# Performance work log

Hardware: AMD Instinct MI355X
Metric: run time of the kernel (lower is better)

## Reference

```python
import math
import jax
import jax.numpy as jnp
from jax import lax

D_MODEL = 1024
BATCH = 8
SEQ = 2048
DEPTH = 1
DEC_BATCH = 32
DEC_SEQ = 32
PAST_LEN = 4096

CHUNK = 64
HEAD_DIM = 64
N_HEADS_DN = 8
N_HEADS_SB = 8
DN_WIDTH = N_HEADS_DN * HEAD_DIM
SB_WIDTH = N_HEADS_SB * HEAD_DIM
MIX_WIDTH = DN_WIDTH + SB_WIDTH
CONV_K = 4
CONV_DIM = 3 * DN_WIDTH
D_FF = 4 * D_MODEL
PLE_DIM = 256
SB_QBLOCK = 128
SB_SCALE = HEAD_DIM ** -0.5
NORM_EPS = 1e-6
SB_OFFSET = CONV_DIM + DN_WIDTH + 2 * N_HEADS_DN
IN_SPLITS = (CONV_DIM, CONV_DIM + DN_WIDTH, CONV_DIM + DN_WIDTH + N_HEADS_DN, SB_OFFSET,
             SB_OFFSET + SB_WIDTH, SB_OFFSET + 2 * SB_WIDTH)
IN_DIM = SB_OFFSET + 3 * SB_WIDTH


def rmsnorm(x, g):
    xf = x.astype(jnp.float32)
    xf = xf * lax.rsqrt(jnp.mean(xf * xf, axis=-1, keepdims=True) + NORM_EPS)
    return xf.astype(x.dtype) * g


def l2norm(x):
    xf = x.astype(jnp.float32)
    return xf * lax.rsqrt(jnp.sum(xf * xf, axis=-1, keepdims=True) + NORM_EPS)


def causal_conv(x, w, state):
    t = x.shape[1]
    xp = jnp.concatenate([state.astype(x.dtype), x], axis=1)
    y = xp[:, 0:t] * w[0]
    for i in range(1, CONV_K):
        y = y + xp[:, i:i + t] * w[i]
    return y, xp[:, t:]


def to_chunks(a, n, l):
    b, _, h = a.shape[:3]
    a = a.reshape((b, n, l, h) + a.shape[3:])
    return jnp.moveaxis(a, (1, 3), (0, 2))


def gated_delta_rule(q, k, v, g, beta, s0):
    b, t, h, dk = q.shape
    dv = v.shape[-1]
    l = min(CHUNK, t)
    n = t // l
    qc, kc, vc = to_chunks(q, n, l), to_chunks(k, n, l), to_chunks(v, n, l)
    gc, bc = to_chunks(g, n, l), to_chunks(beta, n, l)
    gcum = jnp.cumsum(gc, axis=-1)
    idx = jnp.arange(l)
    causal = idx[:, None] >= idx[None, :]
    strict = idx[:, None] > idx[None, :]
    decay = jnp.exp(jnp.where(causal, gcum[..., :, None] - gcum[..., None, :], -jnp.inf))
    kb = kc * bc[..., None]
    a_mat = jnp.where(strict, jnp.einsum('nbhid,nbhjd->nbhij', kb, kc) * decay, 0.0)
    rhs = jnp.concatenate([vc * bc[..., None], kb * jnp.exp(gcum)[..., None]], axis=-1)
    sol = lax.linalg.triangular_solve(a_mat + jnp.eye(l, dtype=a_mat.dtype), rhs,
                                      left_side=True, lower=True, unit_diagonal=True)
    u, w = sol[..., :dv], sol[..., dv:]
    qk = jnp.where(causal, jnp.einsum('nbhid,nbhjd->nbhij', qc, kc) * decay, 0.0)

    def step(s, xs):
        q_i, k_i, u_i, w_i, g_i, qk_i = xs
        v_new = u_i - jnp.einsum('bhld,bhde->bhle', w_i, s)
        o = (jnp.einsum('bhld,bhde->bhle', q_i * jnp.exp(g_i)[..., None], s)
             + jnp.einsum('bhij,bhje->bhie', qk_i, v_new))
        g_last = g_i[..., -1]
        s = (s * jnp.exp(g_last)[..., None, None]
             + jnp.einsum('bhld,bhle->bhde', k_i * jnp.exp(g_last[..., None] - g_i)[..., None], v_new))
        return s, o

    s_fin, o = lax.scan(step, s0, (qc, kc, u, w, gcum, qk))
    o = jnp.moveaxis(o, (0, 2), (1, 3)).reshape(b, t, h, dv)
    return o, s_fin


def stick_breaking_block(q, k, v, q_pos, k_pos):
    z = jnp.einsum('bqhd,bshd->bhqs', q, k).astype(jnp.float32) * SB_SCALE
    valid = k_pos[None, :] < q_pos[:, None]
    log_keep = jnp.where(valid, jax.nn.log_sigmoid(-z), 0.0)
    log_rest = lax.cumsum(log_keep, axis=3, reverse=True) - log_keep
    a = jnp.where(valid, jnp.exp(jax.nn.log_sigmoid(z) + log_rest), 0.0)
    return jnp.einsum('bhqs,bshd->bqhd', a.astype(v.dtype), v)


def stick_breaking(q, k, v, q_offset):
    b, t, h, d = q.shape
    qb = min(SB_QBLOCK, t)
    nb = t // qb
    k_pos = jnp.arange(k.shape[1])
    q_pos = (q_offset + jnp.arange(t)).reshape(nb, qb)
    q_blocks = jnp.moveaxis(q.reshape(b, nb, qb, h, d), 1, 0)
    o = lax.map(lambda a: stick_breaking_block(a[0], k, v, a[1], k_pos), (q_blocks, q_pos))
    return jnp.moveaxis(o, 0, 1).reshape(b, t, h, d)


def trunk_layer(x, p, conv_state, s0, k_past, v_past, g_mix, w_in, conv_w, a_log, dt_bias,
                g_out_dn, g_q_sb, g_k_sb, w_out, g_mlp, w_up, w_down, g_ple, w_ple_gate, w_ple_proj):
    b, t, _ = x.shape
    f32 = jnp.float32
    u = rmsnorm(x, g_mix)
    proj = u @ w_in
    dn_qkv, dn_z, dn_alpha, dn_beta, sb_q, sb_k, sb_v = jnp.split(proj, IN_SPLITS, axis=-1)

    c, new_conv = causal_conv(dn_qkv, conv_w, conv_state)
    c = jax.nn.silu(c)
    qa, ka, va = jnp.split(c, 3, axis=-1)
    qa = l2norm(qa.reshape(b, t, N_HEADS_DN, HEAD_DIM)) * (HEAD_DIM ** -0.5)
    ka = l2norm(ka.reshape(b, t, N_HEADS_DN, HEAD_DIM))
    va = va.reshape(b, t, N_HEADS_DN, HEAD_DIM).astype(f32)
    g = -jnp.exp(a_log.astype(f32)) * jax.nn.softplus(dn_alpha.astype(f32) + dt_bias.astype(f32))
    beta = jax.nn.sigmoid(dn_beta.astype(f32))
    o_a, s_new = gated_delta_rule(qa, ka, va, g, beta, s0.astype(f32))
    z = dn_z.reshape(b, t, N_HEADS_DN, HEAD_DIM)
    o_a = (rmsnorm(o_a.astype(x.dtype), g_out_dn) * jax.nn.silu(z)).reshape(b, t, DN_WIDTH)

    qb = rmsnorm(sb_q.reshape(b, t, N_HEADS_SB, HEAD_DIM), g_q_sb)
    kb = rmsnorm(sb_k.reshape(b, t, N_HEADS_SB, HEAD_DIM), g_k_sb)
    vb = sb_v.reshape(b, t, N_HEADS_SB, HEAD_DIM)
    k_all = jnp.concatenate([k_past.astype(kb.dtype), kb], axis=1)
    v_all = jnp.concatenate([v_past.astype(vb.dtype), vb], axis=1)
    o_b = stick_breaking(qb, k_all, v_all, k_past.shape[1]).reshape(b, t, SB_WIDTH)

    h = x + jnp.concatenate([o_a, o_b.astype(o_a.dtype)], axis=-1) @ w_out
    h = h + jnp.square(jax.nn.relu(rmsnorm(h, g_mlp) @ w_up)) @ w_down
    h = h + jax.nn.sigmoid(rmsnorm(h, g_ple) @ w_ple_gate) * (p @ w_ple_proj)
    return h, new_conv, s_new, kb, vb


def setup_inputs(seed: int = 0) -> dict:
    key = jax.random.key(seed)
    ks = jax.random.split(key, 32)
    f32 = jnp.float32

    def nrm(k, shape, scale):
        return jax.random.normal(k, shape, f32) * scale

    def gain(k, shape):
        return 1.0 + 0.05 * jax.random.normal(k, shape, f32)

    dt = jnp.exp(jax.random.uniform(ks[20], (DEPTH, N_HEADS_DN), f32, math.log(1e-3), math.log(1e-1)))
    return {
        "x_prompt": nrm(ks[0], (BATCH, SEQ, D_MODEL), 1.0),
        "x_sample": nrm(ks[1], (DEC_BATCH, DEC_SEQ, D_MODEL), 1.0),
        "cache_conv": nrm(ks[2], (DEPTH, DEC_BATCH, CONV_K - 1, CONV_DIM), 1.0),
        "state_delta": nrm(ks[3], (DEPTH, DEC_BATCH, N_HEADS_DN, HEAD_DIM, HEAD_DIM), 0.3),
        "cache_k": nrm(ks[4], (DEPTH, DEC_BATCH, PAST_LEN, N_HEADS_SB, HEAD_DIM), 1.0),
        "cache_v": nrm(ks[5], (DEPTH, DEC_BATCH, PAST_LEN, N_HEADS_SB, HEAD_DIM), 1.0),
        "p_prompt": nrm(ks[6], (DEPTH, BATCH, SEQ, PLE_DIM), 1.0),
        "p_sample": nrm(ks[7], (DEPTH, DEC_BATCH, DEC_SEQ, PLE_DIM), 1.0),
        "g_mix": gain(ks[8], (DEPTH, D_MODEL)),
        "w_in": nrm(ks[9], (DEPTH, D_MODEL, IN_DIM), D_MODEL ** -0.5),
        "conv_w": nrm(ks[10], (DEPTH, CONV_K, CONV_DIM), CONV_K ** -0.5),
        "a_log": jnp.log(jax.random.uniform(ks[11], (DEPTH, N_HEADS_DN), f32, 1.0, 16.0)),
        "dt_bias": dt + jnp.log(-jnp.expm1(-dt)),
        "g_out_dn": gain(ks[12], (DEPTH, HEAD_DIM)),
        "g_q_sb": gain(ks[13], (DEPTH, HEAD_DIM)),
        "g_k_sb": gain(ks[14], (DEPTH, HEAD_DIM)),
        "w_out": nrm(ks[15], (DEPTH, MIX_WIDTH, D_MODEL), MIX_WIDTH ** -0.5),
        "g_mlp": gain(ks[16], (DEPTH, D_MODEL)),
        "w_up": nrm(ks[17], (DEPTH, D_MODEL, D_FF), D_MODEL ** -0.5),
        "w_down": nrm(ks[18], (DEPTH, D_FF, D_MODEL), D_FF ** -0.5),
        "g_ple": gain(ks[19], (DEPTH, D_MODEL)),
        "w_ple_gate": nrm(ks[21], (DEPTH, D_MODEL, D_MODEL), D_MODEL ** -0.5),
        "w_ple_proj": nrm(ks[22], (DEPTH, PLE_DIM, D_MODEL), PLE_DIM ** -0.5),
    }


def reference(x_prompt, x_sample, cache_conv, state_delta, cache_k, cache_v, p_prompt, p_sample,
              g_mix, w_in, conv_w, a_log, dt_bias, g_out_dn, g_q_sb, g_k_sb, w_out, g_mlp, w_up,
              w_down, g_ple, w_ple_gate, w_ple_proj):
    bp = x_prompt.shape[0]
    y_prompt, y_sample = x_prompt, x_sample
    conv_p, delta_p, k_p, v_p = [], [], [], []
    conv_s, delta_s, k_s, v_s = [], [], [], []
    for i in range(DEPTH):
        wts = (g_mix[i], w_in[i], conv_w[i], a_log[i], dt_bias[i], g_out_dn[i], g_q_sb[i], g_k_sb[i],
               w_out[i], g_mlp[i], w_up[i], w_down[i], g_ple[i], w_ple_gate[i], w_ple_proj[i])
        y_prompt, c, s, k, v = trunk_layer(
            y_prompt, p_prompt[i],
            jnp.zeros((bp, CONV_K - 1, CONV_DIM), x_prompt.dtype),
            jnp.zeros((bp, N_HEADS_DN, HEAD_DIM, HEAD_DIM), jnp.float32),
            jnp.zeros((bp, 0, N_HEADS_SB, HEAD_DIM), x_prompt.dtype),
            jnp.zeros((bp, 0, N_HEADS_SB, HEAD_DIM), x_prompt.dtype),
            *wts)
        conv_p.append(c); delta_p.append(s); k_p.append(k); v_p.append(v)
        y_sample, c, s, k, v = trunk_layer(
            y_sample, p_sample[i], cache_conv[i], state_delta[i], cache_k[i], cache_v[i], *wts)
        conv_s.append(c); delta_s.append(s); k_s.append(k); v_s.append(v)
    return (y_prompt, y_sample,
            jnp.stack(conv_p), jnp.stack(delta_p), jnp.stack(k_p), jnp.stack(v_p),
            jnp.stack(conv_s), jnp.stack(delta_s), jnp.stack(k_s), jnp.stack(v_s))
```

## Files before the change

kernel.hip:

```cpp
#include <hip/hip_runtime.h>
#include <hip/hip_cooperative_groups.h>
#include <cstdio>
#include <cstdint>
namespace cg = cooperative_groups;
__device__ __forceinline__ int mk_lane_id() { int l; asm volatile("v_mbcnt_lo_u32_b32 %0, -1, 0\n\tv_mbcnt_hi_u32_b32 %0, -1, %0" : "=v"(l)); return l; }
namespace pg8 {
#define PG8_LAS __attribute__((address_space(3)))
typedef unsigned short bf16_t;
typedef short bf16x8 __attribute__((ext_vector_type(8)));
typedef float f32x4 __attribute__((ext_vector_type(4)));
typedef unsigned u32x4 __attribute__((ext_vector_type(4)));
constexpr int BM = 256, BK = 64, HALF = 128, HTB = HALF * BK * 2  , STAGE_BYTES = 8 * HTB, NXCD = 8, WGM = 8;

__host__ __device__ __forceinline__ int lds_byte(int r, int c) { const int st = (r >> 4) * 2 + (c >> 5), rr = r & 15, cc = c & 31, ob = rr * 64 + cc * 2; return st * 1024 + (ob ^ (((ob >> 9) & 1) << 5)); }
__host__ __device__ __forceinline__ void stage_rc(int b, int& R, int& C) { const int st = b / 1024, sb = b % 1024, swz = sb ^ (((sb >> 9) & 1) << 5); R = (st >> 1) * 16 + swz / 64; C = (st & 1) * 32 + (swz % 64) / 2; }
__host__ __device__ __forceinline__ int perm32(int rho) { const int n = rho >> 4, i = rho & 15; return 8 * (i >> 2) + 4 * n + (i & 3); }

struct Unit { int pm, pn, ks; };
struct Gemm { const bf16_t* A; const bf16_t* Bt; int M, N, K, ld; };

struct StaticOrder {
    int nM, nN, nwg, G, c;
    __host__ __device__ void init(int M, int N, int G_, int c_) { nM = M / BM; nN = N / BM; nwg = nM * nN; G = G_; c = c_; }
    __host__ __device__ bool next(int i, Unit& u) const {
// ... 486 lines not shown
        sq = sum8(sq); sk = sum8(sk);
        const float rq = rsqrtf(sq + EPS) * 0.125f, rk = rsqrtf(sk + EPS);
#pragma unroll
        for (int e = 0; e < 8; ++e) { c3[0][e] *= rq; c3[1][e] *= rk; }
        *(LAS u32x4*)(sQ + i * 72 + cg * 8) = pack8f(c3[0]); *(LAS u32x4*)(sK + i * 72 + cg * 8) = pack8f(c3[1]);
    }
    if (wave == 0) {
        float g = 0.f, be = 0.f;
        if (lane < L) { const float al = AB[(size_t)(row0 + lane) * 16 + h], br = AB[(size_t)(row0 + lane) * 16 + 8 + h]; const float xx = al + in_ptr(12)[h];
            const float sp = fmaxf(xx, 0.f) + log1pf(expf(-fabsf(xx))); g = -expf(in_ptr(11)[h]) * sp; be = 1.f / (1.f + expf(-br)); }
        float c = g;
#pragma unroll
        for (int o = 1; o < 64; o <<= 1) { const float t = __shfl_up(c, o); if (lane >= o) c += t; }
        sG[lane] = c; sG[64 + lane] = be;
    }
    __syncthreads();
    DnIn nxt;
    if (next_item < NITEM) dn_fetch(next_item, tid, PROJ, cconv, convw, nxt);
    {
        const int mat = wave >> 2, mt = wave & 3, r16 = lane & 15, g4 = lane >> 4;
        const LAS bf16_t* X = mat ? sQ : sK; bf16x8 af[2];
#pragma unroll
        for (int ks = 0; ks < 2; ++ks) af[ks] = *(const LAS bf16x8*)(X + (16 * mt + r16) * 72 + 32 * ks + 8 * g4);
#pragma unroll
        for (int nt = 0; nt < 4; ++nt) {
            f32x4 acc = {0.f, 0.f, 0.f, 0.f};
#pragma unroll
            for (int ks = 0; ks < 2; ++ks) acc = mfma16(af[ks], *(const LAS bf16x8*)(sK + (16 * nt + r16) * 72 + 32 * ks + 8 * g4), acc);
            const int j = 16 * nt + r16; const float gj = sG[j];
#pragma unroll
            for (int r = 0; r < 4; ++r) { const int ii = 16 * mt + 4 * g4 + r; const float dec = __expf(sG[ii] - gj);
                if (mat == 0) sA[ii * 68 + (j & 3) * 16 + (j >> 2)] = (ii > j) ? sG[64 + ii] * acc[r] * dec : 0.f;
                else sO[3 * 4608 + ii * 72 + j] = (bf16_t)(pk((ii >= j) ? acc[r] * dec : 0.f, 0.f) & 0xffffu); }
        }
    }
    {
        const float gi = sG[i], bi = sG[64 + i], gl = sG[63]; const float egi = __expf(gi), ekl = __expf(gl - gi);
        float t[8];
#pragma unroll
        for (int e = 0; e < 8; ++e) { sR[i * 132 + cg * 8 + e] = c3[2][e] * bi; sR[i * 132 + 64 + cg * 8 + e] = c3[1][e] * bi * egi; t[e] = c3[0][e] * egi; }
        *(u32x4*)(dn + 2 * 8192 + i * 128 + cg * 16) = pack8f(t);
#pragma unroll
        for (int e = 0; e < 8; ++e) sO[2 * 4608 + (cg * 8 + e) * 72 + i] = (bf16_t)(pk(c3[1][e] * ekl, 0.f) & 0xffffu);
        if (tid == 0) ((float*)(ws + WS_GL))[item] = gl;
    }
    __syncthreads();
    {
        const int c = tid >> 2, p = tid & 3;
        float x[16];
#pragma unroll
        for (int jj = 0; jj < 16; ++jj) x[jj] = 0.f;
        if (!(flags & 1))
#pragma unroll
        for (int r = 0; r < 4; ++r) {
            float sd[16], rh[16];
#pragma unroll
            for (int t = 0; t < 16; ++t) { const int ii = 16 * r + t; float s = 0.f; rh[t] = sR[ii * 132 + c];
#pragma unroll
                for (int jj = 0; jj < 4 * r; ++jj) s += sA[ii * 68 + p * 16 + jj] * x[jj];
                sd[t] = s; }
#pragma unroll
            for (int t = 0; t < 16; ++t) { const int ii = 16 * r + t; float s = sd[t];
#pragma unroll
                for (int jj = 4 * r; jj <= (ii >> 2); ++jj) s += sA[ii * 68 + p * 16 + jj] * x[jj];
                s += quad_xor1(s); s += quad_xor2(s);
                const float xi = rh[t] - s, own = (p == (ii & 3)) ? 1.f : 0.f;
                x[ii >> 2] = fmaf(own, xi - x[ii >> 2], x[ii >> 2]); }
        }
        if (c < 64) {
#pragma unroll
            for (int jj = 0; jj < 16; ++jj) sO[0 * 4608 + c * 72 + 4 * jj + p] = (bf16_t)(pk(x[jj], 0.f) & 0xffffu);
        } else {
#pragma unroll
            for (int jj = 0; jj < 16; ++jj) sO[1 * 4608 + (4 * jj + p) * 72 + (c - 64)] = (bf16_t)(pk(x[jj], 0.f) & 0xffffu);
        }
    }
    __syncthreads();
    {
        const int row = tid >> 3, pc = tid & 7;
        *(u32x4*)(dn + 0 * 8192 + row * 128 + pc * 16) = *(const LAS u32x4*)((LAS unsigned char*)sO + 0 * 9216 + row * 144 + pc * 16);
        *(u32x4*)(dn + 1 * 8192 + row * 128 + pc * 16) = *(const LAS u32x4*)((LAS unsigned char*)sO + 1 * 9216 + row * 144 + pc * 16);
        *(u32x4*)(dn + 3 * 8192 + row * 128 + pc * 16) = *(const LAS u32x4*)((LAS unsigned char*)sO + 2 * 9216 + row * 144 + pc * 16);
        *(u32x4*)(dn + 4 * 8192 + row * 128 + pc * 16) = *(const LAS u32x4*)((LAS unsigned char*)sO + 3 * 9216 + row * 144 + pc * 16);
    }
    if (next_item < NITEM) dn_stage(tid, lds, nxt);
    __syncthreads();
}
DI void phase2_rows(const Args& a, const int wv) {
    int tid_ = wv * 64 + mk_lane_id(); asm volatile("" : "+v"(tid_)); const int tid = tid_, lane = tid & 63, wave = tid >> 6;
    const int gw = blockIdx.x * 8 + wave, NGW = gridDim.x * 8;
    unsigned char* ws = ws_ptr();
    const bf16_t* PROJ = (const bf16_t*)(ws + WS_PROJ); bf16_t* QN = (bf16_t*)(ws + WS_QN); bf16_t* KN = (bf16_t*)(ws + WS_KN);
    float gq[8], gk[8];
    { const f32x4 q0 = *(const f32x4*)(in_ptr(14) + (lane & 7) * 8), q1 = *(const f32x4*)(in_ptr(14) + (lane & 7) * 8 + 4), k0 = *(const f32x4*)(in_ptr(15) + (lane & 7) * 8), k1 = *(const f32x4*)(in_ptr(15) + (lane & 7) * 8 + 4);
#pragma unroll
      for (int e = 0; e < 4; ++e) { gq[e] = q0[e]; gq[4 + e] = q1[e]; gk[e] = k0[e]; gk[4 + e] = k1[e]; } }
    for (int rb = gw; rb < NT; rb += 4 * NGW) {
        u32x4 wq[4], wk[4];
#pragma unroll
        for (int t = 0; t < 4; ++t) { const int r = rb + t * NGW; if (r < NT) { const bf16_t* pr = PROJ + (size_t)r * NPROJ + lane * 8;
            wq[t] = *(const u32x4*)(pr + C_SBQ); wk[t] = *(const u32x4*)(pr + C_SBK); } }
#pragma unroll
        for (int t = 0; t < 4; ++t) { const int r = rb + t * NGW; if (r < NT) {
            float q[8], k[8];
            unpack8(wq[t], q); unpack8(wk[t], k);
            float sq = 0.f, sk = 0.f;
#pragma unroll
            for (int e = 0; e < 8; ++e) { sq += q[e] * q[e]; sk += k[e] * k[e]; }
            const float rq = rsqrtf(sum8(sq) * (1.f / 64.f) + EPS), rk = rsqrtf(sum8(sk) * (1.f / 64.f) + EPS);
#pragma unroll
            for (int e = 0; e < 8; ++e) { q[e] = q[e] * rq * gq[e]; k[e] = k[e] * rk * gk[e]; }
            *(u32x4*)(QN + (size_t)r * 512 + lane * 8) = pack8f(q); *(u32x4*)(KN + (size_t)r * 512 + lane * 8) = pack8f(k);
        } }
    }
}
DI void p3_outputs(const int wv, const int bidx, const int nblk) {
    int tid_ = wv * 64 + mk_lane_id(); asm volatile("" : "+v"(tid_)); const int tid = tid_, lane = tid & 63, wave = tid >> 6;
    const int gw = bidx * 8 + wave, NGW = nblk * 8;
    unsigned char* ws = ws_ptr();
    const bf16_t* PROJ = (const bf16_t*)(ws + WS_PROJ); const bf16_t* KN = (const bf16_t*)(ws + WS_KN);
    float* const outp = out_ptr();
    for (int rb = gw; rb < NT; rb += 4 * NGW) {
        u32x4 wk[4], wvv[4];
#pragma unroll
        for (int t = 0; t < 4; ++t) { const int r = rb + t * NGW; if (r < NT) { wk[t] = *(const u32x4*)(KN + (size_t)r * 512 + lane * 8); wvv[t] = *(const u32x4*)(PROJ + (size_t)r * NPROJ + C_SBV + lane * 8); } }
#pragma unroll
        for (int t = 0; t < 4; ++t) { const int r = rb + t * NGW; if (r < NT) {
            float k[8], v[8]; unpack8(wk[t], k); unpack8(wvv[t], v);
            float* ko = outp + (r < NP ? O_KP + (size_t)r * 512 : O_KS + (size_t)(r - NP) * 512) + lane * 8;
            float* vo = outp + (r < NP ? O_VP + (size_t)r * 512 : O_VS + (size_t)(r - NP) * 512) + lane * 8;
            __builtin_nontemporal_store((f32x4){k[0], k[1], k[2], k[3]}, (f32x4*)ko); __builtin_nontemporal_store((f32x4){k[4], k[5], k[6], k[7]}, (f32x4*)(ko + 4));
            __builtin_nontemporal_store((f32x4){v[0], v[1], v[2], v[3]}, (f32x4*)vo); __builtin_nontemporal_store((f32x4){v[4], v[5], v[6], v[7]}, (f32x4*)(vo + 4));
        } }
    }
    for (int idx = bidx * 512 + tid; idx < 40 * 3 * 192; idx += nblk * 512) {
        const int seq = idx / 576, rem = idx - seq * 576, j = rem / 192, cgp = rem - j * 192;
        const int row = seq < 8 ? seq * 2048 + 2045 + j : NP + (seq - 8) * 32 + 29 + j;
        float f[8]; unpack8(*(const u32x4*)(PROJ + (size_t)row * NPROJ + cgp * 8), f);
        float* o = outp + (seq < 8 ? O_CONVP + (size_t)(seq * 3 + j) * 1536 : O_CONVS + (size_t)((seq - 8) * 3 + j) * 1536) + cgp * 8;
        *(f32x4*)o = (f32x4){f[0], f[1], f[2], f[3]}; *(f32x4*)(o + 4) = (f32x4){f[4], f[5], f[6], f[7]};
    }
}
DI void dn_scan_chain(const Args& a, LAS unsigned char* lds, int chain, const int wv) {
    int tid_ = wv * 64 + mk_lane_id(); asm volatile("" : "+v"(tid_)); const int tid = tid_, lane = tid & 63, wave = tid >> 6, r16 = lane & 15, g4 = lane >> 4, s = wave & 3, hh = wave >> 2;
    unsigned char* ws = ws_ptr();
    int b, h, nch, item0, row0, L; bool samp;
    if (chain < 64) { b = chain >> 3; h = chain & 7; nch = 32; item0 = chain * 32; row0 = b * 2048; L = 64; samp = false; }
    else { const int sid = chain - 64; b = sid >> 3; h = sid & 7; nch = 1; item0 = 2048 + sid; row0 = NP + b * 32; L = 32; samp = true; }
    LAS unsigned char* buf0 = lds;
    LAS unsigned char* sST = lds + 92160;
    LAS unsigned char* sVn = lds + 110592;
    LAS float* sOo = (LAS float*)(lds + 119808);
    const unsigned char* dn = ws + WS_DN + (size_t)item0 * 40960;
    const float* GL = (const float*)(ws + WS_GL) + item0;
    const bf16_t* PROJ = (const bf16_t*)(ws + WS_PROJ); bf16_t* OA = (bf16_t*)(ws + WS_OA);
    const int prow = tid >> 3, ppc = tid & 7;
    float S[2][4]; const float* const sd0 = in_ptr(3);
    float* dout = out_ptr() + (samp ? O_DELTAS : O_DELTAP) + (size_t)(b * 8 + h) * 4096;
#pragma unroll
    for (int mt = 0; mt < 2; ++mt)
#pragma unroll
        for (int r = 0; r < 4; ++r) S[mt][r] = samp ? sd0[(size_t)(b * 8 + h) * 4096 + (32 * hh + 16 * mt + 4 * g4 + r) * 64 + 16 * s + r16] : 0.f;
    u32x4 pre[5];
    {
#pragma unroll
        for (int t = 0; t < 5; ++t) pre[t] = *(const u32x4*)(dn + t * 8192 + prow * 128 + ppc * 16);
#pragma unroll
        for (int t = 0; t < 5; ++t) *(LAS u32x4*)(buf0 + t * 9216 + prow * 144 + ppc * 16) = pre[t];
        if (nch > 1) {
#pragma unroll
            for (int t = 0; t < 5; ++t) pre[t] = *(const u32x4*)(dn + (size_t)40960 + t * 8192 + prow * 128 + ppc * 16);
        }
#pragma unroll
        for (int mt = 0; mt < 2; ++mt) { u32x2 w; w.x = pk(S[mt][0], S[mt][1]); w.y = pk(S[mt][2], S[mt][3]); *(LAS u32x2*)(sST + (16 * s + r16) * 144 + (32 * hh + 16 * mt + 4 * g4) * 2) = w; }
    }
    float gout[8];
    { const f32x4 g0 = *(const f32x4*)(in_ptr(13) + ppc * 8), g1 = *(const f32x4*)(in_ptr(13) + ppc * 8 + 4);
#pragma unroll
      for (int e = 0; e < 4; ++e) { gout[e] = g0[e]; gout[4 + e] = g1[e]; } }
    u32x4 zw_n = {0u, 0u, 0u, 0u};
    if (prow < L) zw_n = *(const u32x4*)(PROJ + (size_t)(row0 + prow) * NPROJ + C_Z + h * 64 + ppc * 8);
    float gl_n = GL[0];
    __syncthreads();
    for (int n = 0; n < nch; ++n) {
        const int cur = n & 1;
        LAS unsigned char* STc = sST + cur * 9216; LAS unsigned char* STn = sST + (cur ^ 1) * 9216;
        LAS unsigned char* buf = buf0 + cur * 46080;
        if (n + 1 < nch) {
#pragma unroll
            for (int t = 0; t < 5; ++t) *(LAS u32x4*)(buf0 + (cur ^ 1) * 46080 + t * 9216 + prow * 144 + ppc * 16) = pre[t];
        }
        const u32x4 zw = zw_n; const float eg = __expf(gl_n);
        if (n + 1 < nch) {
            if (prow < L) zw_n = *(const u32x4*)(PROJ + (size_t)(row0 + 64 * (n + 1) + prow) * NPROJ + C_Z + h * 64 + ppc * 8);
            gl_n = GL[n + 1];
        }
        if (n + 2 < nch) {
#pragma unroll
            for (int t = 0; t < 5; ++t) pre[t] = *(const u32x4*)(dn + (size_t)(n + 2) * 40960 + t * 8192 + prow * 128 + ppc * 16);
        }
        bf16x8 bs[2];
#pragma unroll
        for (int ks = 0; ks < 2; ++ks) bs[ks] = *(const LAS bf16x8*)(STc + (16 * s + r16) * 144 + (32 * ks + 8 * g4) * 2);
#pragma unroll
        for (int mt = 0; mt < 2; ++mt) {
            const int i0 = 32 * hh + 16 * mt; f32x4 acc = {0.f, 0.f, 0.f, 0.f};
#pragma unroll
            for (int ks = 0; ks < 2; ++ks) acc = mfma16(*(const LAS bf16x8*)(buf + 1 * 9216 + (i0 + r16) * 144 + (32 * ks + 8 * g4) * 2), bs[ks], acc);
            const u32x2 uw = *(const LAS u32x2*)(buf + 0 * 9216 + (16 * s + r16) * 144 + (i0 + 4 * g4) * 2);
            const float v0 = __uint_as_float(uw.x << 16) - acc[0], v1 = __uint_as_float(uw.x & 0xffff0000u) - acc[1], v2 = __uint_as_float(uw.y << 16) - acc[2], v3 = __uint_as_float(uw.y & 0xffff0000u) - acc[3];
            u32x2 w; w.x = pk(v0, v1); w.y = pk(v2, v3); *(LAS u32x2*)(sVn + (16 * s + r16) * 144 + (i0 + 4 * g4) * 2) = w;
        }
        __syncthreads();
        bf16x8 bv[2];
#pragma unroll
        for (int ks = 0; ks < 2; ++ks) bv[ks] = *(const LAS bf16x8*)(sVn + (16 * s + r16) * 144 + (32 * ks + 8 * g4) * 2);
#pragma unroll
        for (int mt = 0; mt < 2; ++mt) {
            const int i0 = 32 * hh + 16 * mt; f32x4 acc = {0.f, 0.f, 0.f, 0.f};
#pragma unroll
            for (int ks = 0; ks < 2; ++ks) acc = mfma16(*(const LAS bf16x8*)(buf + 2 * 9216 + (i0 + r16) * 144 + (32 * ks + 8 * g4) * 2), bs[ks], acc);
#pragma unroll
            for (int ks = 0; ks < 2; ++ks) acc = mfma16(*(const LAS bf16x8*)(buf + 4 * 9216 + (i0 + r16) * 144 + (32 * ks + 8 * g4) * 2), bv[ks], acc);
#pragma unroll
            for (int r = 0; r < 4; ++r) sOo[(i0 + 4 * g4 + r) * 65 + 16 * s + r16] = acc[r];
        }
#pragma unroll
        for (int mt = 0; mt < 2; ++mt) {
            const int a0 = 32 * hh + 16 * mt; f32x4 acc = {S[mt][0] * eg, S[mt][1] * eg, S[mt][2] * eg, S[mt][3] * eg};
#pragma unroll
            for (int ks = 0; ks < 2; ++ks) acc = mfma16(*(const LAS bf16x8*)(buf + 3 * 9216 + (a0 + r16) * 144 + (32 * ks + 8 * g4) * 2), bv[ks], acc);
#pragma unroll
            for (int r = 0; r < 4; ++r) S[mt][r] = acc[r];
            u32x2 w; w.x = pk(acc[0], acc[1]); w.y = pk(acc[2], acc[3]); *(LAS u32x2*)(STn + (16 * s + r16) * 144 + (a0 + 4 * g4) * 2) = w;
        }
        __syncthreads();
        {
            float o[8], z[8], ss = 0.f;
#pragma unroll
            for (int e = 0; e < 8; ++e) { o[e] = sOo[prow * 65 + ppc * 8 + e]; ss += o[e] * o[e]; }
            const float rs = rsqrtf(sum8(ss) * (1.f / 64.f) + EPS);
            unpack8(zw, z);
#pragma unroll
            for (int e = 0; e < 8; ++e) o[e] = o[e] * rs * gout[e] * (z[e] / (1.f + __expf(-z[e])));
            if (prow < L) *(u32x4*)(OA + (size_t)(row0 + 64 * n + prow) * DM + h * 64 + ppc * 8) = pack8f(o);
        }
    }
    __syncthreads();
#pragma unroll
    for (int mt = 0; mt < 2; ++mt)
#pragma unroll
        for (int r = 0; r < 4; ++r) dout[(32 * hh + 16 * mt + 4 * g4 + r) * 64 + 16 * s + r16] = S[mt][r];
}
DI void attn_item(const Args& a, LAS unsigned char* lds, int it, const int wv) {
    int tid_ = wv * 64 + mk_lane_id(); asm volatile("" : "+v"(tid_)); const int tid = tid_, lane = tid & 63, wave = tid >> 6, r16 = lane & 15, g4 = lane >> 4;
    unsigned char* ws = ws_ptr();
    const bf16_t* PROJ = (const bf16_t*)(ws + WS_PROJ); const bf16_t* QN = (const bf16_t*)(ws + WS_QN); const bf16_t* KN = (const bf16_t*)(ws + WS_KN); bf16_t* OA = (bf16_t*)(ws + WS_OA);
    int b, h, rowbase, nq, qpos0, kb_top; bool samp;
    if (it < 1024) { const int bh = it >> 4, qt = it & 15; b = bh >> 3; h = bh & 7; rowbase = b * 2048 + qt * 128; nq = 128; qpos0 = qt * 128; kb_top = (qpos0 >> 6) + 1; samp = false; }
    else { const int sid = it - 1024; b = sid >> 3; h = sid & 7; rowbase = NP + b * 32; nq = 32; qpos0 = 4096; kb_top = 64; samp = true; }
    LAS bf16_t* sKt = (LAS bf16_t*)(lds);
    LAS bf16_t* sVt = (LAS bf16_t*)(lds + 9216);
    LAS float* sRm = (LAS float*)(lds + 18432);
    const int qi = 16 * wave + r16; const bool wvalid = (16 * wave < nq);
    const int qrow = rowbase + (wvalid ? qi : 0), qpos = qpos0 + qi;
    bf16x8 qf[2];
#pragma unroll
    for (int ks = 0; ks < 2; ++ks) qf[ks] = *(const bf16x8*)(QN + (size_t)qrow * 512 + h * 64 + 32 * ks + 8 * g4);
    f32x4 o[4];
#pragma unroll
    for (int nt = 0; nt < 4; ++nt) o[nt] = (f32x4){0.f, 0.f, 0.f, 0.f};
    float R = 0.f; bool wdone = !wvalid;
    const int key = tid >> 3, cg = tid & 7;
    const float* const cK = in_ptr(4); const float* const cV = in_ptr(5);
#define ATT_LOADKV(KB) do { const int kp = 64 * (KB) + key; kw = (u32x4){0u, 0u, 0u, 0u}; vw = (u32x4){0u, 0u, 0u, 0u}; \
        if (!samp || kp >= 4096) { const int j = samp ? kp - 4096 : kp; \
            if (!samp || j < 32) { const int krow = samp ? NP + b * 32 + j : b * 2048 + j; \
                kw = *(const u32x4*)(KN + (size_t)krow * 512 + h * 64 + cg * 8); vw = *(const u32x4*)(PROJ + (size_t)krow * NPROJ + C_SBV + h * 64 + cg * 8); } \
        } else { const size_t off = ((size_t)(b * 4096 + kp) * 8 + h) * 64 + cg * 8; \
            const f32x4 k0 = *(const f32x4*)(cK + off), k1 = *(const f32x4*)(cK + off + 4), v0 = *(const f32x4*)(cV + off), v1 = *(const f32x4*)(cV + off + 4); \
            kw = pg8::pack8(k0, k1); vw = pg8::pack8(v0, v1); } } while (0)
    u32x4 kw, vw;
    ATT_LOADKV(kb_top);
    for (int kb = kb_top; kb >= 0; --kb) {
        {
            *(LAS u32x4*)(sKt + key * 72 + cg * 8) = kw;
            sVt[(cg * 8 + 0) * 72 + key] = (bf16_t)(vw.x & 0xffffu); sVt[(cg * 8 + 1) * 72 + key] = (bf16_t)(vw.x >> 16);
            sVt[(cg * 8 + 2) * 72 + key] = (bf16_t)(vw.y & 0xffffu); sVt[(cg * 8 + 3) * 72 + key] = (bf16_t)(vw.y >> 16);
            sVt[(cg * 8 + 4) * 72 + key] = (bf16_t)(vw.z & 0xffffu); sVt[(cg * 8 + 5) * 72 + key] = (bf16_t)(vw.z >> 16);
            sVt[(cg * 8 + 6) * 72 + key] = (bf16_t)(vw.w & 0xffffu); sVt[(cg * 8 + 7) * 72 + key] = (bf16_t)(vw.w >> 16);
        }
        if (kb > 0) ATT_LOADKV(kb - 1);
        __syncthreads();
        const bool wact = !wdone && (64 * kb < qpos0 + 16 * wave + 15);
        if (wact) {
            float zz[4][4], sp[4][4], tl[4], tot[4], aft[4];
#pragma unroll
            for (int mt = 0; mt < 4; ++mt) {
                f32x4 acc = {0.f, 0.f, 0.f, 0.f};
#pragma unroll
                for (int ks = 0; ks < 2; ++ks) acc = mfma16(*(const LAS bf16x8*)(sKt + (16 * mt + r16) * 72 + 32 * ks + 8 * g4), qf[ks], acc);
                tl[mt] = 0.f;
#pragma unroll
                for (int r = 0; r < 4; ++r) { const float z = acc[r] * (0.125f * 1.44269504f); const bool valid = (64 * kb + 16 * mt + 4 * g4 + r) < qpos;
                    const float spv = (z > 60.f) ? z : __builtin_amdgcn_logf(1.f + __builtin_amdgcn_exp2f(z));
                    zz[mt][r] = z; sp[mt][r] = valid ? spv : 0.f; tl[mt] += sp[mt][r]; }
                const float v1 = __shfl_xor(tl[mt], 16), v2 = __shfl_xor(tl[mt], 32), v3 = __shfl_xor(tl[mt], 48);
                tot[mt] = tl[mt] + v1 + v2 + v3;
                aft[mt] = ((g4 ^ 1) > g4 ? v1 : 0.f) + ((g4 ^ 2) > g4 ? v2 : 0.f) + ((g4 ^ 3) > g4 ? v3 : 0.f);
            }
            float pa[4][4];
            float later = 0.f;
#pragma unroll
            for (int mt = 3; mt >= 0; --mt) {
                float c = R + later + aft[mt];
#pragma unroll
                for (int r = 3; r >= 0; --r) { c += sp[mt][r]; const bool valid = (64 * kb + 16 * mt + 4 * g4 + r) < qpos; pa[mt][r] = valid ? __builtin_amdgcn_exp2f(zz[mt][r] - c) : 0.f; }
                later += tot[mt];
            }
            R += later;
            bf16x8 pf[2];
#pragma unroll
            for (int ks = 0; ks < 2; ++ks) { u32x4 w; w.x = pk(pa[2 * ks][0], pa[2 * ks][1]); w.y = pk(pa[2 * ks][2], pa[2 * ks][3]); w.z = pk(pa[2 * ks + 1][0], pa[2 * ks + 1][1]); w.w = pk(pa[2 * ks + 1][2], pa[2 * ks + 1][3]);
                pf[ks] = __builtin_bit_cast(bf16x8, w); }
#pragma unroll
            for (int nt = 0; nt < 4; ++nt)
#pragma unroll
                for (int ks = 0; ks < 2; ++ks) {
                    const s16x4 lo = *(const LAS s16x4*)(sVt + (16 * nt + r16) * 72 + 32 * ks + 4 * g4), hi = *(const LAS s16x4*)(sVt + (16 * nt + r16) * 72 + 32 * ks + 16 + 4 * g4);
                    o[nt] = mfma16(pf[ks], __builtin_shufflevector(lo, hi, 0, 1, 2, 3, 4, 5, 6, 7), o[nt]);
                }
        }
        {
            float rm = R;
            rm = fminf(rm, __shfl_xor(rm, 1)); rm = fminf(rm, __shfl_xor(rm, 2)); rm = fminf(rm, __shfl_xor(rm, 4)); rm = fminf(rm, __shfl_xor(rm, 8)); rm = fminf(rm, __shfl_xor(rm, 16)); rm = fminf(rm, __shfl_xor(rm, 32));
            if (!wvalid) rm = 1e30f;
            if (rm > SB_THRESH * 1.44269504f) wdone = true;
            if (lane == 0) sRm[wave] = rm;
        }
        __syncthreads();
        float m = sRm[0];
#pragma unroll
        for (int w = 1; w < 8; ++w) m = fminf(m, sRm[w]);
        if (m > SB_THRESH * 1.44269504f) break;
    }
#undef ATT_LOADKV
    if (wvalid) {
#pragma unroll
        for (int nt = 0; nt < 4; ++nt)
#pragma unroll
            for (int r = 0; r < 4; ++r) OA[(size_t)(rowbase + 16 * wave + 4 * g4 + r) * DM + 512 + h * 64 + 16 * nt + r16] = (bf16_t)(pk(o[nt][r], 0.f) & 0xffffu);
    }
    __syncthreads();
}
DI void tail_reduce(int mode, int S, const int wv) {
    int tid_ = wv * 64 + mk_lane_id(); asm volatile("" : "+v"(tid_)); const int tid = tid_, lane = tid & 63, wave = tid >> 6;
    const int gw = blockIdx.x * 8 + wave, NGW = gridDim.x * 8;
    unsigned char* ws = ws_ptr();
    const bf16_t* PART = (const bf16_t*)(ws + WS_PART); bf16_t* HB = (bf16_t*)(ws + WS_HB);
    for (int rl = gw; rl < 1024; rl += NGW) {
        const int row = NP + rl;
        f32x4 acc[4];
#pragma unroll
        for (int j = 0; j < 4; ++j) acc[j] = (f32x4){0.f, 0.f, 0.f, 0.f};
#pragma unroll 4
        for (int s = 0; s < S; ++s) {
            const u32x2* p = (const u32x2*)(PART + (size_t)s * 1048576 + (size_t)rl * 1024);
#pragma unroll
            for (int j = 0; j < 4; ++j) { const u32x2 w = __builtin_nontemporal_load(p + lane + 64 * j); acc[j] += (f32x4){__uint_as_float(w.x << 16), __uint_as_float(w.x & 0xffff0000u), __uint_as_float(w.y << 16), __uint_as_float(w.y & 0xffff0000u)}; }
        }
        if (mode == 7) {
            const float rs = pg8::row_rs((const float*)(ws + WS_SS2), row);
            const bf16_t* PP = (const bf16_t*)(ws + WS_PP) + (size_t)row * DM; float* y = out_ptr() + O_Y + (size_t)row * DM;
#pragma unroll
            for (int j = 0; j < 4; ++j) { const u32x2 hw = ((const u32x2*)(HB + (size_t)row * DM))[lane + 64 * j]; const u32x2 pw = ((const u32x2*)PP)[lane + 64 * j];
                const f32x4 h = {__uint_as_float(hw.x << 16), __uint_as_float(hw.x & 0xffff0000u), __uint_as_float(hw.y << 16), __uint_as_float(hw.y & 0xffff0000u)};
                const f32x4 pp = {__uint_as_float(pw.x << 16), __uint_as_float(pw.x & 0xffff0000u), __uint_as_float(pw.y << 16), __uint_as_float(pw.y & 0xffff0000u)};
                const f32x4 t = acc[j] * (-rs);
                const f32x4 e = {__expf(t[0]), __expf(t[1]), __expf(t[2]), __expf(t[3])};
                ((f32x4*)y)[lane + 64 * j] = h + pp / (e + 1.f); }
        } else {
            const float* xs = in_ptr(1) + (size_t)rl * DM; float ss = 0.f;
#pragma unroll
            for (int j = 0; j < 4; ++j) { f32x4 base;
                if (mode == 4) base = ((const f32x4*)xs)[lane + 64 * j];
                else { const u32x2 hw = ((const u32x2*)(HB + (size_t)row * DM))[lane + 64 * j]; base = (f32x4){__uint_as_float(hw.x << 16), __uint_as_float(hw.x & 0xffff0000u), __uint_as_float(hw.y << 16), __uint_as_float(hw.y & 0xffff0000u)}; }
                const f32x4 v = acc[j] + base; ss += pg8::dot4(v);
                u32x2 o; o.x = pk(v[0], v[1]); o.y = pk(v[2], v[3]); ((u32x2*)(HB + (size_t)row * DM))[lane + 64 * j] = o; }
            ss = wave_sum(ss);
            float* SS = (float*)(ws + (mode == 4 ? WS_SS1 : WS_SS2));
            if (lane < 16) SS[(size_t)row * 16 + lane] = (lane == 0) ? ss : 0.f;
        }
    }
}
#ifndef PROBE_FLAGS
#define PROBE_FLAGS 0
#endif
#ifndef PROBE_REPEAT
#define PROBE_REPEAT -1
#endif
#ifndef MK_SPLIT
#define MK_SPLIT 0
#endif
__global__ void __launch_bounds__(512, 2) hybrid_fwd(Args a) {
    extern __shared__ __attribute__((aligned(16))) unsigned char lds_raw[];
    LAS unsigned char* lds = (LAS unsigned char*)lds_raw;
    cg::grid_group grid = cg::this_grid();
    const int lo = a.ph_lo, hi = a.ph_hi;
    volatile LAS unsigned* MISC = (volatile LAS unsigned*)(lds + MISC_OFF);
    const int wv = __builtin_amdgcn_readfirstlane((int)threadIdx.x >> 6);
    if (threadIdx.x < 2) MISC[threadIdx.x] = 0u;
    __syncthreads();
    const int bar_off = a.li * 16384;
    (void)xcd_barrier_post((unsigned*)(ws_ptr() + WS_CTL + bar_off), MISC, wv);
    if (lo < 0) grid.sync();
    const int G = gridDim.x, c = blockIdx.x;
    typedef pg8::bf16_t pb;
#define IN(k) (lo <= (k) && (k) < hi)
#define SEAM_NOW() do { XcdBarrier xb_; xb_.bar = (unsigned*)(ws_ptr() + WS_CTL + bar_off); xb_.x = xb_xcc_id(); xb_.st = MISC; xb_.wv = wv; xcd_barrier(xb_); } while (0)
#define SEAM(k) do { if (IN(k) && IN((k) + 1)) { XcdBarrier xb_; xb_.bar = (unsigned*)(ws_ptr() + WS_CTL + bar_off); xb_.x = xb_xcc_id(); xb_.st = MISC; xb_.wv = wv; xcd_barrier(xb_); } } while (0)
    if (IN(0)) phase0(a, lds, wv);
    SEAM(0);
    if (IN(1)) {
        unsigned char* const ws = ws_ptr(); (void)ws;
        { pg8::Gemm g{(const pb*)(ws + WS_U), (const pb*)(ws + WS_WIN), NT, NPROJ, DM, DM}; pg8::StaticOrder S; S.init(NT, NPROJ, G, c);
          pg8::EpiProj E{(pb*)(ws + WS_PROJ), (float*)(ws + WS_AB)};
          pg8::gemm_phase<pg8::EpiProj, pg8::StaticOrder, true, true, 1024, 1024>(lds, g, S, E, wv); }
    }
    SEAM(1);
    if (IN(2)) {
        unsigned char* const ws = ws_ptr(); (void)ws;
        const int flags = (lo == 0) ? a.pad : 0;
        if (!(flags & 4)) {
            if (c < NITEM) { int t_ = wv * 64 + mk_lane_id(); asm volatile("" : "+v"(t_)); DnIn d0; dn_fetch(c, t_, (const bf16_t*)(ws + WS_PROJ), in_ptr(2), in_ptr(10), d0); dn_stage(t_, lds, d0); }
            __syncthreads();
            for (int it = c; it < NITEM; it += G) dn_prep_item(a, lds, it, it + G, flags, wv);
        }
        if (!(flags & 2)) phase2_rows(a, wv);
    }
    SEAM(2);
    if (IN(3)) {
        unsigned char* const ws = ws_ptr(); (void)ws;
        if (G >= 128) {
            if (c < 64) dn_scan_chain(a, lds, c, wv);
            else { for (int ch = c; ch < 320; ch += G - 64) dn_scan_chain(a, lds, ch, wv);
                   for (int it = c - 64; it < 1280; it += G - 64) attn_item(a, lds, it, wv);
                 }
        } else {
            for (int w = c; w < 320 + 1280; w += G) { if (w < 320) dn_scan_chain(a, lds, w, wv); else attn_item(a, lds, w - 320, wv); }
        }
    }
    SEAM(3);
    if (IN(4)) {
        unsigned char* const ws = ws_ptr(); (void)ws;
        { pg8::Gemm g{(const pb*)(ws + WS_OA), (const pb*)(ws + WS_WOUT), NP, DM, DM, DM}; pg8::StaticOrder S; S.init(NP, DM, G, c);
          pg8::EpiRes<false> E{in_ptr(0), in_ptr(1), (pb*)(ws + WS_HB), (float*)(ws + WS_SS1)};
          pg8::gemm_phase<pg8::EpiRes<false>, pg8::StaticOrder, true, true, 1024, 1024>(lds, g, S, E, wv); }
        { pg8::Gemm g{(const pb*)(ws + WS_OA), (const pb*)(ws + WS_WOUT), NT, DM, 256, DM}; pg8::TailOrder T; T.init(4, G, c);
          pg8::EpiPart E{(pb*)(ws + WS_PART)};
          pg8::gemm_phase<pg8::EpiPart, pg8::TailOrder, true, true, 256, 1024>(lds, g, T, E, wv); }
        if (G >= 128) { if (c >= 64) {
          pg8::Gemm g{(const pb*)(ws + WS_PB), (const pb*)(ws + WS_WPJ), NT, DM, 256, 256}; pg8::StaticOrder S; S.init(NT, DM, G - 64, c - 64);
          pg8::EpiBf E{(pb*)(ws + WS_PP), DM};
          pg8::gemm_phase<pg8::EpiBf, pg8::StaticOrder, true, true, 256, 256>(lds, g, S, E, wv); } }
        else { pg8::Gemm g{(const pb*)(ws + WS_PB), (const pb*)(ws + WS_WPJ), NT, DM, 256, 256}; pg8::StaticOrder S; S.init(NT, DM, G, c);
          pg8::EpiBf E{(pb*)(ws + WS_PP), DM};
          pg8::gemm_phase<pg8::EpiBf, pg8::StaticOrder, true, true, 256, 256>(lds, g, S, E, wv); }
        SEAM_NOW(); tail_reduce(4, 4, wv);
    }
    SEAM(4);
    if (IN(5)) {
        unsigned char* const ws = ws_ptr(); (void)ws;
        pg8::Gemm g{(const pb*)(ws + WS_HB), (const pb*)(ws + WS_WUP), NT, FF, DM, DM}; pg8::StaticOrder S; S.init(NT, FF, G, c);
        pg8::EpiUp E{(const float*)(ws + WS_SS1), (pb*)(ws + WS_ACT)};
        pg8::gemm_phase<pg8::EpiUp, pg8::StaticOrder, true, true, 1024, 1024>(lds, g, S, E, wv);
    }
    SEAM(5);
    if (IN(6)) {
        unsigned char* const ws = ws_ptr(); (void)ws;
        { pg8::Gemm g{(const pb*)(ws + WS_ACT), (const pb*)(ws + WS_WDN), NP, DM, FF, FF}; pg8::StaticOrder S; S.init(NP, DM, G, c);
          pg8::EpiRes<true> E{nullptr, nullptr, (pb*)(ws + WS_HB), (float*)(ws + WS_SS2)};
          pg8::gemm_phase<pg8::EpiRes<true>, pg8::StaticOrder, true, true, 4096, 4096>(lds, g, S, E, wv); }
        { pg8::Gemm g{(const pb*)(ws + WS_ACT), (const pb*)(ws + WS_WDN), NT, DM, 256, FF}; pg8::TailOrder T; T.init(16, G, c);
          pg8::EpiPart E{(pb*)(ws + WS_PART)};
          pg8::gemm_phase<pg8::EpiPart, pg8::TailOrder, true, true, 256, 4096>(lds, g, T, E, wv); }
        SEAM_NOW(); tail_reduce(6, 16, wv);
    }
    SEAM(6);
    if (IN(7)) {
        unsigned char* const ws = ws_ptr(); (void)ws;
        { pg8::Gemm g{(const pb*)(ws + WS_HB), (const pb*)(ws + WS_WGT), NP, DM, DM, DM}; pg8::StaticOrder S; S.init(NP, DM, G, c);
          pg8::EpiOut E{(const float*)(ws + WS_SS2), (const pb*)(ws + WS_HB), (const pb*)(ws + WS_PP), out_ptr() + O_Y};
          pg8::gemm_phase<pg8::EpiOut, pg8::StaticOrder, true, true, 1024, 1024>(lds, g, S, E, wv); }
        { pg8::Gemm g{(const pb*)(ws + WS_HB), (const pb*)(ws + WS_WGT), NT, DM, 256, DM}; pg8::TailOrder T; T.init(4, G, c);
          pg8::EpiPart E{(pb*)(ws + WS_PART)};
          pg8::gemm_phase<pg8::EpiPart, pg8::TailOrder, true, true, 256, 1024>(lds, g, T, E, wv); }
        if (G >= 128) { if (c >= 64) p3_outputs(wv, c - 64, G - 64); } else p3_outputs(wv, c, G);
        SEAM_NOW(); tail_reduce(7, 4, wv);
    }
#undef IN
#undef SEAM
}

extern "C" void kernel_launch(void* const* d_in, const int* in_sizes, int n_in, void* d_out, int out_size, void* d_ws, size_t ws_size, hipStream_t stream) {
    static int grid = 0;
    if (grid == 0) {
        if (n_in != 23 || ws_size < WS_END) { fprintf(stderr, "kernel_launch: expected 23 inputs and >= %zu bytes of workspace (got %d, %zu)\n", (size_t)WS_END, n_in, ws_size); grid = -1; return; }
        int dev = 0, cus = 0, per_cu = 0;
        hipGetDevice(&dev); hipDeviceGetAttribute(&cus, hipDeviceAttributeMultiprocessorCount, dev);
        if (hipFuncSetAttribute((const void*)hybrid_fwd, hipFuncAttributeMaxDynamicSharedMemorySize, LDS_BYTES) != hipSuccess) { fprintf(stderr, "kernel_launch: hipFuncSetAttribute failed\n"); grid = -1; return; }
        if (hipOccupancyMaxActiveBlocksPerMultiprocessor(&per_cu, (const void*)hybrid_fwd, 512, LDS_BYTES) != hipSuccess || per_cu < 1) { fprintf(stderr, "kernel_launch: occupancy query says %d blocks per CU\n", per_cu); (void)hipGetLastError(); per_cu = 1; }
        grid = cus * 1;
        if (per_cu < 1) grid = -1;
    }
    if (grid < 0) return;
    if (hipMemsetAsync((char*)d_ws + WS_CTL, 0, CTL_BYTES, stream) != hipSuccess) { fprintf(stderr, "kernel_launch: hipMemsetAsync failed\n"); return; }
    Args a{};
    for (int i = 0; i < 23; ++i) a.in[i] = (const float*)d_in[i];
    a.out = (float*)d_out; a.ws = (unsigned char*)d_ws;
#if MK_SPLIT
    for (int k = 0; k < 8; ++k) { a.ph_lo = k; a.ph_hi = k + 1; hipLaunchKernelGGL(hybrid_fwd, dim3(grid), dim3(512), LDS_BYTES, stream, a); }
#else
#if PROBE_REPEAT >= 0
    for (int part = 0; part < 2; ++part) {
        a.ph_lo = part ? PROBE_REPEAT : 0; a.ph_hi = part ? 8 : PROBE_REPEAT + 1; a.li = part; a.pad = part ? 0 : PROBE_FLAGS;
        void* args[] = {&a};
        hipError_t e = hipLaunchCooperativeKernel((const void*)hybrid_fwd, dim3(grid), dim3(512), args, LDS_BYTES, stream);
        if (e != hipSuccess) fprintf(stderr, "cooperative launch failed: %s (grid %d)\n", hipGetErrorString(e), grid);
    }
#else
    a.ph_lo = 0; a.ph_hi = 8;
    void* args[] = {&a};
    hipError_t e = hipLaunchCooperativeKernel((const void*)hybrid_fwd, dim3(grid), dim3(512), args, LDS_BYTES, stream);
    if (e != hipSuccess) fprintf(stderr, "cooperative launch failed: %s (grid %d)\n", hipGetErrorString(e), grid);
#endif
#endif
}
```

Measured before the change: 870.4 us.

## Split tail reduction into half-row work items and revert softplus to natural-log form

Measured after the change: 862.2 us. Within noise of the previous version (-0.9%).

```diff
diff --git a/kernel.hip b/kernel.hip
--- a/kernel.hip
+++ b/kernel.hip
@@ -812,9 +812,8 @@
                 for (int ks = 0; ks < 2; ++ks) acc = mfma16(*(const LAS bf16x8*)(sKt + (16 * mt + r16) * 72 + 32 * ks + 8 * g4), qf[ks], acc);
                 tl[mt] = 0.f;
 #pragma unroll
-                for (int r = 0; r < 4; ++r) { const float z = acc[r] * (0.125f * 1.44269504f); const bool valid = (64 * kb + 16 * mt + 4 * g4 + r) < qpos;
-                    const float spv = (z > 60.f) ? z : __builtin_amdgcn_logf(1.f + __builtin_amdgcn_exp2f(z));
-                    zz[mt][r] = z; sp[mt][r] = valid ? spv : 0.f; tl[mt] += sp[mt][r]; }
+                for (int r = 0; r < 4; ++r) { const float z = acc[r] * 0.125f; const bool valid = (64 * kb + 16 * mt + 4 * g4 + r) < qpos;
+                    zz[mt][r] = z; sp[mt][r] = valid ? fmaxf(z, 0.f) + __logf(1.f + __expf(-fabsf(z))) : 0.f; tl[mt] += sp[mt][r]; }
                 const float v1 = __shfl_xor(tl[mt], 16), v2 = __shfl_xor(tl[mt], 32), v3 = __shfl_xor(tl[mt], 48);
                 tot[mt] = tl[mt] + v1 + v2 + v3;
                 aft[mt] = ((g4 ^ 1) > g4 ? v1 : 0.f) + ((g4 ^ 2) > g4 ? v2 : 0.f) + ((g4 ^ 3) > g4 ? v3 : 0.f);
@@ -825,7 +824,7 @@
             for (int mt = 3; mt >= 0; --mt) {
                 float c = R + later + aft[mt];
 #pragma unroll
-                for (int r = 3; r >= 0; --r) { c += sp[mt][r]; const bool valid = (64 * kb + 16 * mt + 4 * g4 + r) < qpos; pa[mt][r] = valid ? __builtin_amdgcn_exp2f(zz[mt][r] - c) : 0.f; }
+                for (int r = 3; r >= 0; --r) { c += sp[mt][r]; const bool valid = (64 * kb + 16 * mt + 4 * g4 + r) < qpos; pa[mt][r] = valid ? __expf(zz[mt][r] - c) : 0.f; }
                 later += tot[mt];
             }
             R += later;
@@ -845,14 +844,14 @@
             float rm = R;
             rm = fminf(rm, __shfl_xor(rm, 1)); rm = fminf(rm, __shfl_xor(rm, 2)); rm = fminf(rm, __shfl_xor(rm, 4)); rm = fminf(rm, __shfl_xor(rm, 8)); rm = fminf(rm, __shfl_xor(rm, 16)); rm = fminf(rm, __shfl_xor(rm, 32));
             if (!wvalid) rm = 1e30f;
-            if (rm > SB_THRESH * 1.44269504f) wdone = true;
+            if (rm > SB_THRESH) wdone = true;
             if (lane == 0) sRm[wave] = rm;
         }
         __syncthreads();
         float m = sRm[0];
 #pragma unroll
         for (int w = 1; w < 8; ++w) m = fminf(m, sRm[w]);
-        if (m > SB_THRESH * 1.44269504f) break;
+        if (m > SB_THRESH) break;
     }
 #undef ATT_LOADKV
     if (wvalid) {
@@ -868,38 +867,38 @@
     const int gw = blockIdx.x * 8 + wave, NGW = gridDim.x * 8;
     unsigned char* ws = ws_ptr();
     const bf16_t* PART = (const bf16_t*)(ws + WS_PART); bf16_t* HB = (bf16_t*)(ws + WS_HB);
-    for (int rl = gw; rl < 1024; rl += NGW) {
-        const int row = NP + rl;
-        f32x4 acc[4];
-#pragma unroll
-        for (int j = 0; j < 4; ++j) acc[j] = (f32x4){0.f, 0.f, 0.f, 0.f};
-#pragma unroll 4
+    for (int it = gw; it < 2048; it += NGW) {
+        const int rl = it >> 1, jb = 2 * (it & 1), row = NP + rl;
+        f32x4 acc[2];
+#pragma unroll
+        for (int j = 0; j < 2; ++j) acc[j] = (f32x4){0.f, 0.f, 0.f, 0.f};
+#pragma unroll
         for (int s = 0; s < S; ++s) {
             const u32x2* p = (const u32x2*)(PART + (size_t)s * 1048576 + (size_t)rl * 1024);
 #pragma unroll
-            for (int j = 0; j < 4; ++j) { const u32x2 w = __builtin_nontemporal_load(p + lane + 64 * j); acc[j] += (f32x4){__uint_as_float(w.x << 16), __uint_as_float(w.x & 0xffff0000u), __uint_as_float(w.y << 16), __uint_as_float(w.y & 0xffff0000u)}; }
+            for (int j = 0; j < 2; ++j) { const u32x2 w = p[lane + 64 * (jb + j)]; acc[j] += (f32x4){__uint_as_float(w.x << 16), __uint_as_float(w.x & 0xffff0000u), __uint_as_float(w.y << 16), __uint_as_float(w.y & 0xffff0000u)}; }
         }
         if (mode == 7) {
             const float rs = pg8::row_rs((const float*)(ws + WS_SS2), row);
             const bf16_t* PP = (const bf16_t*)(ws + WS_PP) + (size_t)row * DM; float* y = out_ptr() + O_Y + (size_t)row * DM;
 #pragma unroll
-            for (int j = 0; j < 4; ++j) { const u32x2 hw = ((const u32x2*)(HB + (size_t)row * DM))[lane + 64 * j]; const u32x2 pw = ((const u32x2*)PP)[lane + 64 * j];
+            for (int j = 0; j < 2; ++j) { const u32x2 hw = ((const u32x2*)(HB + (size_t)row * DM))[lane + 64 * (jb + j)]; const u32x2 pw = ((const u32x2*)PP)[lane + 64 * (jb + j)];
                 const f32x4 h = {__uint_as_float(hw.x << 16), __uint_as_float(hw.x & 0xffff0000u), __uint_as_float(hw.y << 16), __uint_as_float(hw.y & 0xffff0000u)};
                 const f32x4 pp = {__uint_as_float(pw.x << 16), __uint_as_float(pw.x & 0xffff0000u), __uint_as_float(pw.y << 16), __uint_as_float(pw.y & 0xffff0000u)};
                 const f32x4 t = acc[j] * (-rs);
                 const f32x4 e = {__expf(t[0]), __expf(t[1]), __expf(t[2]), __expf(t[3])};
-                ((f32x4*)y)[lane + 64 * j] = h + pp / (e + 1.f); }
+                ((f32x4*)y)[lane + 64 * (jb + j)] = h + pp / (e + 1.f); }
         } else {
             const float* xs = in_ptr(1) + (size_t)rl * DM; float ss = 0.f;
 #pragma unroll
-            for (int j = 0; j < 4; ++j) { f32x4 base;
-                if (mode == 4) base = ((const f32x4*)xs)[lane + 64 * j];
-                else { const u32x2 hw = ((const u32x2*)(HB + (size_t)row * DM))[lane + 64 * j]; base = (f32x4){__uint_as_float(hw.x << 16), __uint_as_float(hw.x & 0xffff0000u), __uint_as_float(hw.y << 16), __uint_as_float(hw.y & 0xffff0000u)}; }
+            for (int j = 0; j < 2; ++j) { f32x4 base;
+                if (mode == 4) base = ((const f32x4*)xs)[lane + 64 * (jb + j)];
+                else { const u32x2 hw = ((const u32x2*)(HB + (size_t)row * DM))[lane + 64 * (jb + j)]; base = (f32x4){__uint_as_float(hw.x << 16), __uint_as_float(hw.x & 0xffff0000u), __uint_as_float(hw.y << 16), __uint_as_float(hw.y & 0xffff0000u)}; }
                 const f32x4 v = acc[j] + base; ss += pg8::dot4(v);
-                u32x2 o; o.x = pk(v[0], v[1]); o.y = pk(v[2], v[3]); ((u32x2*)(HB + (size_t)row * DM))[lane + 64 * j] = o; }
+                u32x2 o; o.x = pk(v[0], v[1]); o.y = pk(v[2], v[3]); ((u32x2*)(HB + (size_t)row * DM))[lane + 64 * (jb + j)] = o; }
             ss = wave_sum(ss);
             float* SS = (float*)(ws + (mode == 4 ? WS_SS1 : WS_SS2));
-            if (lane < 16) SS[(size_t)row * 16 + lane] = (lane == 0) ? ss : 0.f;
+            if (lane < 8) SS[(size_t)row * 16 + 4 * jb + lane] = (lane == 0) ? ss : 0.f;
         }
     }
 }
```
